# Optimization experiments

Measured on AMD Instinct MI355X. Metric: run time of the kernel, lower is better.

The kernel has to match this reference:

```python
import jax, jax.numpy as jnp
from jax import lax

D_MODEL = 1024
BATCH = 32
SEQ = 256
DEPTH = 4
DEC_BATCH = 2
DEC_SEQ = 2048
PAST_LEN = 512

GRID_W = 64
N_MIXERS = 4
N_ATTN = (DEPTH + 3) // 4
N_SGU = (DEPTH + 2) // 4
N_SCONV = (DEPTH + 1) // 4
N_FOURIER = DEPTH // 4
N_HEADS = 16
N_KV_HEADS = 4
HEAD_DIM = 64
Q_PER_KV = N_HEADS // N_KV_HEADS
WINDOW = 128
BLOCK = 128
ROPE_THETA = 10000.0
SGU_CHUNK = 128
SGU_GROUPS = 8
SGU_GROUP_DIM = D_MODEL // SGU_GROUPS
FOURIER_GROUPS = 8
FOURIER_GROUP_DIM = D_MODEL // FOURIER_GROUPS
CONV_W = 3
D_FF = 2816
EPS = 1e-6
NEG_BIG = -1e30


def rms_norm(x, g):
    xf = x.astype(jnp.float32)
    y = xf * lax.rsqrt(jnp.mean(xf * xf, axis=-1, keepdims=True) + EPS)
    return (y * g.astype(jnp.float32)).astype(x.dtype)


def layer_norm(x, g):
    xf = x.astype(jnp.float32)
    mu = jnp.mean(xf, axis=-1, keepdims=True)
    xc = xf - mu
    y = xc * lax.rsqrt(jnp.mean(xc * xc, axis=-1, keepdims=True) + EPS)
    return (y * g.astype(jnp.float32)).astype(x.dtype)


def modulate(x, g, shift, scale):
    return rms_norm(x, g) * (1 + scale) + shift


def conv3_centred(x, w):
    xp = jnp.pad(x, ((0, 0), (1, 1), (0, 0)))
    return xp[:, :-2] * w[0] + xp[:, 1:-1] * w[1] + xp[:, 2:] * w[2]


def _rotate(x, pos):
    half = x.shape[-1] // 2
    inv = ROPE_THETA ** (-jnp.arange(half, dtype=jnp.float32) / half)
    ang = pos.astype(jnp.float32)[:, None] * inv[None, :]
    cos = jnp.cos(ang)[None, :, None, :]
    sin = jnp.sin(ang)[None, :, None, :]
    x1 = x[..., :half].astype(jnp.float32)
    x2 = x[..., half:].astype(jnp.float32)
    return jnp.concatenate([x1 * cos - x2 * sin, x2 * cos + x1 * sin], axis=-1).astype(x.dtype)


def axial_rope(x):
    t = jnp.arange(x.shape[1])
    row, col = t // GRID_W, t % GRID_W
    h = x.shape[-1] // 2
    return jnp.concatenate([_rotate(x[..., :h], row), _rotate(x[..., h:], col)], axis=-1)


def split_qkv(h, wqkv):
    B, T, _ = h.shape
    qkv = h @ wqkv
    nq, nk = N_HEADS * HEAD_DIM, N_KV_HEADS * HEAD_DIM
    q = qkv[..., :nq].reshape(B, T, N_HEADS, HEAD_DIM)
    k = qkv[..., nq:nq + nk].reshape(B, T, N_KV_HEADS, HEAD_DIM)
    v = qkv[..., nq + nk:].reshape(B, T, N_KV_HEADS, HEAD_DIM)
    return q, k, v


def context_attention(q, k, v, sink):
    B, S = q.shape[:2]
    nq = S // BLOCK
    qb = q.reshape(B, nq, BLOCK, N_KV_HEADS, Q_PER_KV, HEAD_DIM).transpose(1, 0, 2, 3, 4, 5)
    sink_l = sink.astype(jnp.float32).reshape(N_KV_HEADS, Q_PER_KV)[None, :, :, None, None]
    scale = HEAD_DIM ** -0.5

    def one_block(qblk):
        s = jnp.einsum('bqkgd,bskd->bkgqs', qblk, k).astype(jnp.float32) * scale
        s = jnp.concatenate([s, jnp.broadcast_to(sink_l, s.shape[:-1] + (1,))], axis=-1)
        p = jax.nn.softmax(s, axis=-1)[..., :-1].astype(v.dtype)
        return jnp.einsum('bkgqs,bskd->bqkgd', p, v)

    o = lax.map(one_block, qb)
    return o.transpose(1, 0, 2, 3, 4, 5).reshape(B, S, N_HEADS * HEAD_DIM)


def latent_attention(q, k, v, ck, cv, sink):
    B, T = q.shape[:2]
    nb = T // BLOCK
    P = ck.shape[1]
    L = 3 * BLOCK
    qb = q.reshape(B, nb, BLOCK, N_KV_HEADS, Q_PER_KV, HEAD_DIM)

    def band(x):
        xp = jnp.pad(x, ((0, 0), (BLOCK, BLOCK), (0, 0), (0, 0)))
        xp = xp.reshape(B, nb + 2, BLOCK, N_KV_HEADS, HEAD_DIM)
        return jnp.concatenate([xp[:, :-2], xp[:, 1:-1], xp[:, 2:]], axis=2)

    kb, vb = band(k), band(v)
    qpos = jnp.arange(nb)[:, None] * BLOCK + jnp.arange(BLOCK)[None, :]
    kpos = jnp.arange(nb)[:, None] * BLOCK - BLOCK + jnp.arange(L)[None, :]
    rel = kpos[:, None, :] - qpos[:, :, None]
    valid = (jnp.abs(rel) <= WINDOW) & (kpos[:, None, :] >= 0) & (kpos[:, None, :] < T)
    scale = HEAD_DIM ** -0.5
    s_loc = jnp.einsum('bnqkgd,bnskd->bnkgqs', qb, kb).astype(jnp.float32) * scale
    s_loc = jnp.where(valid[None, :, None, None], s_loc, NEG_BIG)
    s_ctx = jnp.einsum('bnqkgd,bskd->bnkgqs', qb, ck).astype(jnp.float32) * scale
    sink_l = sink.astype(jnp.float32).reshape(N_KV_HEADS, Q_PER_KV)[None, None, :, :, None, None]
    s = jnp.concatenate([s_loc, s_ctx, jnp.broadcast_to(sink_l, s_loc.shape[:-1] + (1,))], axis=-1)
    p = jax.nn.softmax(s, axis=-1)
    p_loc = p[..., :L].astype(v.dtype)
    p_ctx = p[..., L:L + P].astype(v.dtype)
    o = (jnp.einsum('bnkgqs,bnskd->bnqkgd', p_loc, vb)
         + jnp.einsum('bnkgqs,bskd->bnqkgd', p_ctx, cv))
    return o.reshape(B, T, N_HEADS * HEAD_DIM)


def attn_mixer_context(h, wqkv, wo, sink):
    q, k, v = split_qkv(h, wqkv)
    return context_attention(q, k, v, sink) @ wo, k, v


def attn_mixer_latent(h, ck, cv, wqkv, wo, sink):
    q, k, v = split_qkv(h, wqkv)
    q, k = axial_rope(q), axial_rope(k)
    return latent_attention(q, k, v, ck, cv, sink) @ wo


def sgu_mixer(h, w_in, ln_g, w_s, b_s, w_out):
    B, T, _ = h.shape
    z = jax.nn.gelu(h @ w_in)
    u, v = z[..., :D_MODEL], z[..., D_MODEL:]
    v = layer_norm(v, ln_g)
    n = T // SGU_CHUNK
    vc = v.reshape(B, n, SGU_CHUNK, SGU_GROUPS, SGU_GROUP_DIM)
    mixed = jnp.einsum('gpr,bnrgc->bnpgc', w_s, vc) + b_s.T[None, None, :, :, None]
    return (u * mixed.reshape(B, T, D_MODEL)) @ w_out


def short_conv_mixer(h, w_in, conv_w, w_out):
    p = h @ w_in
    b, cg, xin = p[..., :D_MODEL], p[..., D_MODEL:2 * D_MODEL], p[..., 2 * D_MODEL:]
    y = conv3_centred(cg * xin, conv_w)
    return (b * y) @ w_out


def fourier_mixer(h, w_out):
    B, T, _ = h.shape
    hg = h.astype(jnp.float32).reshape(B, T, FOURIER_GROUPS, FOURIER_GROUP_DIM)
    f = jnp.fft.fft2(hg, axes=(1, 3), norm='ortho').real
    return f.reshape(B, T, D_MODEL).astype(h.dtype) @ w_out


def conv_ffn(h, w_up, conv_w, w_down):
    a = conv3_centred(h @ w_up, conv_w)
    g, u = a[..., :D_FF], a[..., D_FF:]
    return (jax.nn.silu(g) * u) @ w_down


def setup_inputs(seed: int = 0) -> dict:
    key = jax.random.key(seed)
    ks = jax.random.split(key, 32)
    D = D_MODEL
    qkv_out = (N_HEADS + 2 * N_KV_HEADS) * HEAD_DIM

    def nrm(k, shape, scale):
        return jax.random.normal(k, shape, jnp.float32) * scale

    return {
        'x_prompt': nrm(ks[0], (BATCH, SEQ, D), 1.0),
        'x_sample': nrm(ks[1], (DEC_BATCH, DEC_SEQ, D), 1.0),
        'cache_k': nrm(ks[2], (DEC_BATCH, N_ATTN, PAST_LEN, N_KV_HEADS, HEAD_DIM), 1.0),
        'cache_v': nrm(ks[3], (DEC_BATCH, N_ATTN, PAST_LEN, N_KV_HEADS, HEAD_DIM), 1.0),
        'c': nrm(ks[4], (DEC_BATCH, D), 1.0),
        'c_ctx': nrm(ks[5], (D,), 1.0),
        'ada_w': nrm(ks[6], (DEPTH, D, 6 * D), 0.5 * D ** -0.5),
        'ada_b': nrm(ks[7], (DEPTH, 6 * D), 0.02),
        'norm_mix_g': 1.0 + nrm(ks[8], (DEPTH, D), 0.02),
        'norm_ffn_g': 1.0 + nrm(ks[9], (DEPTH, D), 0.02),
        'final_g': 1.0 + nrm(ks[10], (D,), 0.02),
        'attn_wqkv': nrm(ks[11], (N_ATTN, D, qkv_out), D ** -0.5),
        'attn_wo': nrm(ks[12], (N_ATTN, N_HEADS * HEAD_DIM, D), (N_HEADS * HEAD_DIM) ** -0.5),
        'attn_sink': nrm(ks[13], (N_ATTN, N_HEADS), 0.5),
        'sgu_w_in': nrm(ks[14], (N_SGU, D, 2 * D), D ** -0.5),
        'sgu_ln_g': 1.0 + nrm(ks[15], (N_SGU, D), 0.02),
        'sgu_w_s': nrm(ks[16], (N_SGU, SGU_GROUPS, SGU_CHUNK, SGU_CHUNK), SGU_CHUNK ** -0.5),
        'sgu_b_s': 1.0 + nrm(ks[17], (N_SGU, SGU_GROUPS, SGU_CHUNK), 0.02),
        'sgu_w_out': nrm(ks[18], (N_SGU, D, D), D ** -0.5),
        'sc_w_in': nrm(ks[19], (N_SCONV, D, 3 * D), D ** -0.5),
        'sc_conv': nrm(ks[20], (N_SCONV, CONV_W, D), CONV_W ** -0.5),
        'sc_w_out': nrm(ks[21], (N_SCONV, D, D), D ** -0.5),
        'fn_w_out': nrm(ks[22], (N_FOURIER, D, D), D ** -0.5),
        'ffn_w_up': nrm(ks[23], (DEPTH, D, 2 * D_FF), D ** -0.5),
        'ffn_conv': nrm(ks[24], (DEPTH, CONV_W, 2 * D_FF), CONV_W ** -0.5),
        'ffn_w_down': nrm(ks[25], (DEPTH, D_FF, D), D_FF ** -0.5),
    }


def reference(x_prompt, x_sample, cache_k, cache_v, c, c_ctx, ada_w, ada_b, norm_mix_g,
              norm_ffn_g, final_g, attn_wqkv, attn_wo, attn_sink, sgu_w_in, sgu_ln_g, sgu_w_s,
              sgu_b_s, sgu_w_out, sc_w_in, sc_conv, sc_w_out, fn_w_out, ffn_w_up, ffn_conv,
              ffn_w_down):
    xp, xs = x_prompt, x_sample
    new_k, new_v = [], []
    for l in range(DEPTH):
        kind, j = l % N_MIXERS, l // N_MIXERS
        mod_p = (jax.nn.silu(c_ctx) @ ada_w[l] + ada_b[l])[None, None, :]
        mod_s = (jax.nn.silu(c) @ ada_w[l] + ada_b[l])[:, None, :]
        sh1p, sc1p, g1p, sh2p, sc2p, g2p = jnp.split(mod_p, 6, axis=-1)
        sh1s, sc1s, g1s, sh2s, sc2s, g2s = jnp.split(mod_s, 6, axis=-1)
        hp = modulate(xp, norm_mix_g[l], sh1p, sc1p)
        hs = modulate(xs, norm_mix_g[l], sh1s, sc1s)
        if kind == 0:
            dp, kp, vp = attn_mixer_context(hp, attn_wqkv[j], attn_wo[j], attn_sink[j])
            new_k.append(kp)
            new_v.append(vp)
            ds = attn_mixer_latent(hs, cache_k[:, j], cache_v[:, j], attn_wqkv[j], attn_wo[j],
                                   attn_sink[j])
        elif kind == 1:
            dp = sgu_mixer(hp, sgu_w_in[j], sgu_ln_g[j], sgu_w_s[j], sgu_b_s[j], sgu_w_out[j])
            ds = sgu_mixer(hs, sgu_w_in[j], sgu_ln_g[j], sgu_w_s[j], sgu_b_s[j], sgu_w_out[j])
        elif kind == 2:
            dp = short_conv_mixer(hp, sc_w_in[j], sc_conv[j], sc_w_out[j])
            ds = short_conv_mixer(hs, sc_w_in[j], sc_conv[j], sc_w_out[j])
        else:
            dp = fourier_mixer(hp, fn_w_out[j])
            ds = fourier_mixer(hs, fn_w_out[j])
        xp = xp + g1p * dp
        xs = xs + g1s * ds
        hp = modulate(xp, norm_ffn_g[l], sh2p, sc2p)
        hs = modulate(xs, norm_ffn_g[l], sh2s, sc2s)
        xp = xp + g2p * conv_ffn(hp, ffn_w_up[l], ffn_conv[l], ffn_w_down[l])
        xs = xs + g2s * conv_ffn(hs, ffn_w_up[l], ffn_conv[l], ffn_w_down[l])
    y_prompt = rms_norm(xp, final_g)
    y_sample = rms_norm(xs, final_g)
    new_cache_k = jnp.stack(new_k, axis=1)
    new_cache_v = jnp.stack(new_v, axis=1)
    return (y_prompt, y_sample, new_cache_k, new_cache_v)
```

## Files before the change

### kernel.hip

```cpp
#include <hip/hip_runtime.h>
#include <cstdio>

#define LAS __attribute__((address_space(3)))
#define GAS __attribute__((address_space(1)))
typedef unsigned short bf16_t;
typedef short bf16x8 __attribute__((ext_vector_type(8)));
typedef float f32x4 __attribute__((ext_vector_type(4)));
typedef float f32x2 __attribute__((ext_vector_type(2)));
typedef unsigned u32x4 __attribute__((ext_vector_type(4)));
typedef unsigned u32x2 __attribute__((ext_vector_type(2)));

constexpr int D = 1024, MP = 8192, MS = 4096, M = MP + MS, DFF = 2816, TS = 2048, TP = 256;
constexpr float EPS = 1e-6f;
constexpr int NWAVES = 8;
#ifndef MK_PER_PHASE
#define MK_PER_PHASE 0
#endif
#ifndef MK_PH_LO
#define MK_PH_LO 0
#endif
#ifndef MK_PH_HI
#define MK_PH_HI 21
#endif
#ifndef MK_MASK
// ... 262 lines not shown
typedef const GAS float* cfp_t;
struct Frame {
    LAS unsigned char* lds; int tid, lane, wave, G, blk;
    const __attribute__((address_space(4))) cfp_t* in; float* out; unsigned char* ws;
};
__device__ __forceinline__ void frame_refresh(Frame& F) {
    int ln = pg8::lane_id(); asm volatile("" : "+v"(ln)); F.lane = ln; F.tid = F.wave * 64 + ln;
}
constexpr int RING_BYTES = 131072, XCH_OFF = RING_BYTES  , MISC_OFF = XCH_OFF + 8192 + 320, LDS_BYTES = 147456;
__device__ __forceinline__ int vec_plain(int pm) { return pm < 32 ? 0 : 1 + (pm - 32) / 8; }
__device__ __forceinline__ int vec_conv(int pm) { return pm < 32 ? 0 : 1 + (pm - 32) / 9; }

struct EpiBase {
    unsigned char* ws_; int l, aux;
    __device__ __forceinline__ unsigned char* wsp() const { unsigned long long w = (unsigned long long)ws_; asm volatile("" : "+s"(w)); return (unsigned char*)(GAS unsigned char*)w; }
    __device__ __forceinline__ static const __attribute__((address_space(4))) cfp_t* kargs() { unsigned long long kp = (unsigned long long)__builtin_amdgcn_kernarg_segment_ptr(); asm volatile("" : "+s"(kp)); return (const __attribute__((address_space(4))) cfp_t*)kp; }
    __device__ __forceinline__ static const float* inp(const __attribute__((address_space(4))) cfp_t* ka, int k) { return (const float*)ka[k]; }
    __device__ __forceinline__ static float* outp(const __attribute__((address_space(4))) cfp_t* ka) { return (float*)(GAS float*)ka[26]; }
    __device__ __forceinline__ static LAS float* xch() { extern __shared__ __attribute__((aligned(16))) unsigned char lds_base_[]; return (LAS float*)((LAS unsigned char*)lds_base_ + XCH_OFF); }
};
template <bool FINAL>
struct EpiResNorm : EpiBase {
    static constexpr bool PERM = false;
    __device__ __forceinline__ void operator()(f32x4 (&acc)[2][2][4][2], const Unit& u, int wid, int ) const {
        int lane_ = pg8::lane_id(); asm volatile("" : "+v"(lane_));
        const int lane = lane_, wr = wid >> 2, wc = wid & 3, fr = lane & 15, fq = lane >> 4; (void)wr; (void)wc; (void)fr; (void)fq;
        unsigned char* ws = wsp(); const auto ka = kargs();
        const int isdn = aux & 1, rep = (aux >> 1) & 1, inst = 2 * l + isdn + 8 * rep;
        float* Xr = (float*)(ws + WS_X); float* X = rep ? (float*)(ws + WS_TOTAL) : Xr;
        const float* src0 = (!isdn && l == 0) ? inp(ka, 0) : Xr; const float* src1 = (!isdn && l == 0) ? inp(ka, 1) : Xr + (size_t)MP * D;
        const float* modl = (const float*)(ws + WS_MOD) + l * 3 * 6 * D; const int gate_idx = isdn ? 5 : 2;
        const float* gn = FINAL ? inp(ka, 10) : (isdn ? inp(ka, 8) + (l + 1) * D : inp(ka, 9) + l * D);
        const float* modn = isdn ? modl + 3 * 6 * D : modl; const int sh_idx = isdn ? 0 : 3;
        bf16_t* HN = (bf16_t*)(ws + WS_HN); float* Y = outp(ka);
        float* xs = (float*)(ws + WS_XS) + (size_t)inst * M * 4; unsigned* cnt = (unsigned*)(ws + WS_CTL + CTL_CNT) + inst * 48 * 16; unsigned* tmo = (unsigned*)(ws + WS_CTL + CTL_TMO);
        LAS float* L = xch();
        const int col0 = u.pn * 256 + wc * 32 + 4 * fq, vec = vec_plain(u.pm), tid = wid * 64 + lane;
        const float* gate = modl + vec * 6 * D + gate_idx * D;
        const float* src = u.row0 < MP ? src0 + (size_t)u.row0 * D : src1 + (size_t)(u.row0 - MP) * D;
        LAS float* P = L;
        LAS float* S = L + 1024;
        {
            f32x4 gv[2][2];
#pragma unroll
            for (int bj = 0; bj < 2; ++bj)
#pragma unroll
                for (int n = 0; n < 2; ++n) gv[bj][n] = *(const f32x4*)(gate + col0 + bj * 128 + n * 16);
#pragma unroll
            for (int ai = 0; ai < 2; ++ai)
#pragma unroll
                for (int m = 0; m < 4; ++m) { const int r = ai * 128 + wr * 64 + m * 16 + fr; const float* sp = src + (size_t)r * D + col0; float* xp = X + (size_t)(u.row0 + r) * D + col0; float ss = 0.f;
#pragma unroll
                    for (int bj = 0; bj < 2; ++bj)
#pragma unroll
                        for (int n = 0; n < 2; ++n) { const f32x4 sv = *(const f32x4*)(sp + bj * 128 + n * 16); const f32x4 x1 = sv + gv[bj][n] * acc[ai][bj][m][n]; acc[ai][bj][m][n] = x1;
                            if (!FINAL) *(f32x4*)(xp + bj * 128 + n * 16) = x1; ss += (x1[0] * x1[0] + x1[1] * x1[1]) + (x1[2] * x1[2] + x1[3] * x1[3]); }
                    ss = rows_sum(ss);
                    if (fq == 0) P[r * 4 + wc] = ss;
                    asm volatile("" ::: "memory"); }
        }
        LDS_WAIT(); __builtin_amdgcn_s_barrier(); asm volatile("" ::: "memory");
        if (tid < 256) { const f32x4 p = *(const LAS f32x4*)(P + tid * 4); const float tot = (p[0] + p[1]) + (p[2] + p[3]);
            __hip_atomic_store(xs + (size_t)(u.row0 + tid) * 4 + u.pn, tot, __ATOMIC_RELAXED, __HIP_MEMORY_SCOPE_AGENT); }
        asm volatile("s_waitcnt vmcnt(0)" ::: "memory");
        if (tid < 256 && (tid & 63) == 0) __hip_atomic_fetch_add(cnt + 16 * u.pm, 1u, __ATOMIC_RELAXED, __HIP_MEMORY_SCOPE_AGENT);
        if (tid < 64) { unsigned sp_ = 0;
            while ((unsigned)__builtin_amdgcn_readfirstlane(__hip_atomic_load(cnt + 16 * u.pm, __ATOMIC_RELAXED, __HIP_MEMORY_SCOPE_AGENT)) < 16u) {
                __builtin_amdgcn_s_sleep(1);
                if ((++sp_ & 1023u) == 0u) { if (__hip_atomic_load(tmo, __ATOMIC_RELAXED, __HIP_MEMORY_SCOPE_AGENT)) break; if (sp_ > (1u << 22)) { __hip_atomic_store(tmo, 1u, __ATOMIC_RELAXED, __HIP_MEMORY_SCOPE_AGENT); break; } } }
        }
        asm volatile("s_waitcnt vmcnt(0) lgkmcnt(0)" ::: "memory"); __builtin_amdgcn_s_barrier(); asm volatile("" ::: "memory");
        if (tid < 256) { const float* sl = xs + (size_t)(u.row0 + tid) * 4; float t = 0.f;
#pragma unroll
            for (int k = 0; k < 4; ++k) t += __hip_atomic_load(sl + k, __ATOMIC_RELAXED, __HIP_MEMORY_SCOPE_AGENT);
            S[tid] = rsqrtf(t * (1.f / D) + EPS); }
        LDS_WAIT(); __builtin_amdgcn_s_barrier(); asm volatile("" ::: "memory");
        {
            f32x4 gm[2][2], sh[2][2];
#pragma unroll
            for (int bj = 0; bj < 2; ++bj)
#pragma unroll
                for (int n = 0; n < 2; ++n) { const int c = col0 + bj * 128 + n * 16; gm[bj][n] = *(const f32x4*)(gn + c);
                    if (!FINAL) { const float* mv = modn + vec * 6 * D; gm[bj][n] = gm[bj][n] * (1.f + *(const f32x4*)(mv + (sh_idx + 1) * D + c)); sh[bj][n] = *(const f32x4*)(mv + sh_idx * D + c); } }
#pragma unroll
            for (int ai = 0; ai < 2; ++ai)
#pragma unroll
                for (int m = 0; m < 4; ++m) { const int r = ai * 128 + wr * 64 + m * 16 + fr; const float rs = S[r];
#pragma unroll
                    for (int bj = 0; bj < 2; ++bj)
#pragma unroll
                        for (int n = 0; n < 2; ++n) { const int c = col0 + bj * 128 + n * 16;
                            if (FINAL) { *(f32x4*)(Y + (size_t)(u.row0 + r) * D + c) = acc[ai][bj][m][n] * rs * gm[bj][n]; }
// ... 218 lines not shown
        const int part = u.pm & 1, ch0 = (u.pm >> 1) * 256, tok0 = u.pn * 256;
        bf16_t* base; int T, t0;
        if (tok0 < MP) { T = TP; base = YT + (size_t)(tok0 / TP) * D * 2 * TP; t0 = 0; }
        else { T = TS; base = YT + (size_t)32 * D * 2 * TP + (size_t)((tok0 - MP) / TS) * D * 2 * TS; t0 = (tok0 - MP) % TS; }
        const int c0 = wc * 32 + 8 * fq;
#pragma unroll
        for (int ai = 0; ai < 2; ++ai)
#pragma unroll
            for (int m = 0; m < 4; ++m) { bf16_t* rowp = base + (size_t)(ch0 + ai * 128 + wr * 64 + m * 16 + fr) * 2 * T + part * T + t0 + c0;
#pragma unroll
                for (int bj = 0; bj < 2; ++bj) { const f32x4 v0 = acc[ai][bj][m][0], v1 = acc[ai][bj][m][1];
                    u32x4 w; w.x = cvt_pk_bf16(v0[0], v0[1]); w.y = cvt_pk_bf16(v0[2], v0[3]); w.z = cvt_pk_bf16(v1[0], v1[1]); w.w = cvt_pk_bf16(v1[2], v1[3]);
                    *(u32x4*)(rowp + bj * 128) = w; } }
    }
};
struct OrderFn1 {
    int G, c; const char* A1; const char* H;
    __device__ __forceinline__ bool next(int i, Unit& u) const {
        const int L = i * G + c; if (L >= 384) return false;
        u.pm = L & 7; u.pn = L >> 3; u.row0 = 0; u.a = A1 + (size_t)(u.pm & 1) * 256 * 256 * 2; u.b = H + (size_t)u.pn * 256 * D * 2 + (size_t)(u.pm >> 1) * 512; return true; }
};
struct OrderFn2 {
    int c; int samp; const char* A2; const char* YT;
    __device__ __forceinline__ bool next(int i, Unit& u) const {
        if (i > 0) return false;
        if (samp) { if (c >= 64) return false; const int b = c >> 5, tm = (c >> 2) & 7; u.pm = tm; u.pn = c & 3; u.row0 = MP + b * TS + 256 * tm;
            u.a = A2 + (size_t)tm * 256 * 2 * TS * 2; u.b = YT + (size_t)32 * D * 2 * TP * 2 + (size_t)b * D * 2 * TS * 2 + (size_t)u.pn * 256 * 2 * TS * 2; return true; }
        if (c < 64 || c >= 192) return false; const int j = c - 64, s = j >> 2; u.pm = 0; u.pn = j & 3; u.row0 = s * TP;
        u.a = A2; u.b = YT + (size_t)s * D * 2 * TP * 2 + (size_t)u.pn * 256 * 2 * TP * 2; return true; }
};

__device__ __forceinline__ void p0_transpose_item(const float* W, int K, int N, bf16_t* WT, int drow0, LAS float* scr, int kb, int n0, int lane) {
    const int k0 = 64 * kb;
#pragma unroll 8
    for (int i = 0; i < 32; ++i) { const int kk = 2 * i + (lane >> 5); scr[kk * 33 + (lane & 31)] = W[(size_t)(k0 + kk) * N + n0 + (lane & 31)]; }
    LDS_WAIT(); asm volatile("" ::: "memory");
    const int c = lane & 7;
#pragma unroll
    for (int j = 0; j < 4; ++j) { const int n = (lane >> 3) + 8 * j; const LAS float* s = scr + (8 * c) * 33 + n;
        u32x4 o; o.x = pk2(s[0 * 33], s[1 * 33]); o.y = pk2(s[2 * 33], s[3 * 33]); o.z = pk2(s[4 * 33], s[5 * 33]); o.w = pk2(s[6 * 33], s[7 * 33]);
        *(u32x4*)(WT + (size_t)(drow0 + n) * K + k0 + 8 * c) = o; }
    LDS_WAIT(); asm volatile("" ::: "memory");
}
__device__ __forceinline__ int map_plain(int n) { return n; }
__device__ __forceinline__ int map_up(int n) { return n < DFF ? 256 * (n >> 7) + (n & 127) : 256 * ((n - DFF) >> 7) + 128 + ((n - DFF) & 127); }
__device__ __forceinline__ int map_sc(int n) {
    if (n < D) return (3 * (n >> 8) + 2) * 256 + (n & 255);
    const int x = n >= 2 * D, ch = n - D - x * D; return (3 * (ch >> 8) + ((ch >> 7) & 1)) * 256 + x * 128 + (ch & 127);
}
__device__ __forceinline__ void p0_tjob(int& it, int NGW, LAS float* scr, int lane, const float* W, bf16_t* WT, int K, int N, int map) {
    const int nblk = N / 32, nitems = (K / 64) * nblk;
    for (; it < nitems; it += NGW) { const int kb = it / nblk, n0 = (it % nblk) * 32; const int dr = map == 0 ? n0 : (map == 1 ? map_up(n0) : map_sc(n0));
        p0_transpose_item(W, K, N, WT, dr, scr, kb, n0, lane); }
    it -= nitems;
}
__device__ __forceinline__ void p0_prologue(Frame& F) {
    unsigned char* ws = F.ws;
    {
        LAS float* scr = (LAS float*)(F.lds + F.wave * 16384);
        const int gw = F.blk * NWAVES + F.wave, NGW = F.G * NWAVES;
        int it = gw;
        p0_tjob(it, NGW, scr, F.lane, ((const float*)F.in[11]), (bf16_t*)(ws + WS_WQKV), D, 1536, 0);
        p0_tjob(it, NGW, scr, F.lane, ((const float*)F.in[12]), (bf16_t*)(ws + WS_WO), D, D, 0);
        p0_tjob(it, NGW, scr, F.lane, ((const float*)F.in[14]), (bf16_t*)(ws + WS_WSGI), D, 2048, 0);
        p0_tjob(it, NGW, scr, F.lane, ((const float*)F.in[18]), (bf16_t*)(ws + WS_WSGO), D, D, 0);
        p0_tjob(it, NGW, scr, F.lane, ((const float*)F.in[19]), (bf16_t*)(ws + WS_WSCI), D, 3072, 2);
        p0_tjob(it, NGW, scr, F.lane, ((const float*)F.in[21]), (bf16_t*)(ws + WS_WSCO), D, D, 0);
        p0_tjob(it, NGW, scr, F.lane, ((const float*)F.in[22]), (bf16_t*)(ws + WS_WFNO), D, D, 0);
#pragma unroll 1
        for (int l = 0; l < 4; ++l) p0_tjob(it, NGW, scr, F.lane, ((const float*)F.in[23]) + (size_t)l * D * 2 * DFF, (bf16_t*)(ws + WS_WUP + l * WUP_BYTES), D, 2 * DFF, 1);
#pragma unroll 1
        for (int l = 0; l < 4; ++l) p0_tjob(it, NGW, scr, F.lane, ((const float*)F.in[25]) + (size_t)l * DFF * D, (bf16_t*)(ws + WS_WDN + l * WDN_BYTES), DFF, D, 0);
    }
    __syncthreads();
    {
        LAS float* sv = (LAS float*)F.lds;
        LAS float* red = sv + 3 * D;
        for (int i = F.tid; i < D; i += 512) { const float a = ((const float*)F.in[5])[i], b = ((const float*)F.in[4])[i], d = ((const float*)F.in[4])[D + i];
            sv[i] = a / (1.f + expf(-a)); sv[D + i] = b / (1.f + expf(-b)); sv[2 * D + i] = d / (1.f + expf(-d)); }
        __syncthreads();
        float* MODp = (float*)(ws + WS_MOD);
        const int kg = F.tid >> 3, cq = F.tid & 7;
        for (int it = F.blk; it < 768; it += F.G) {
            const int l = it / 192, n0 = (it % 192) * 32;
            const float* w = ((const float*)F.in[6]) + (size_t)l * D * 6 * D + n0 + 4 * cq;
            f32x4 a0 = {0, 0, 0, 0}, a1 = a0, a2 = a0;
#pragma unroll 4
            for (int k = kg; k < D; k += 64) { const f32x4 wv = *(const f32x4*)(w + (size_t)k * 6 * D); a0 += sv[k] * wv; a1 += sv[D + k] * wv; a2 += sv[2 * D + k] * wv; }
            *(LAS f32x4*)(red + (kg * 3 + 0) * 32 + 4 * cq) = a0; *(LAS f32x4*)(red + (kg * 3 + 1) * 32 + 4 * cq) = a1; *(LAS f32x4*)(red + (kg * 3 + 2) * 32 + 4 * cq) = a2;
            __syncthreads();
            if (F.tid < 96) { const int v = F.tid >> 5, cc = F.tid & 31; float s = 0.f;
                for (int g = 0; g < 64; ++g) s += red[(g * 3 + v) * 32 + cc];
                MODp[(l * 3 + v) * 6 * D + n0 + cc] = s + ((const float*)F.in[7])[l * 6 * D + n0 + cc]; }
            __syncthreads();
        }
    }
    {
        const size_t gt = (size_t)F.blk * 512 + F.tid, NGT = (size_t)F.G * 512;
        bf16_t* CK = (bf16_t*)(ws + WS_CK); bf16_t* CVT = (bf16_t*)(ws + WS_CVT); bf16_t* WSb = (bf16_t*)(ws + WS_WS);
        for (size_t i = gt; i < 2 * 512 * 256; i += NGT) { CK[i] = (bf16_t)f2bf(((const float*)F.in[2])[i]);
            const int d = i & 63, kvh = (i >> 6) & 3, j = (i >> 8) & 511, b = i >> 17; CVT[((size_t)(b * 4 + kvh) * 64 + d) * 512 + j] = (bf16_t)f2bf(((const float*)F.in[3])[i]); }
        for (size_t i = gt; i < 8 * 128 * 128; i += NGT) WSb[i] = (bf16_t)f2bf(((const float*)F.in[16])[i]);
        float* rope = (float*)(ws + WS_ROPE);
        for (size_t i = gt; i < 1024; i += NGT) { const int pos = i >> 4, fi = i & 15; const float ang = (float)pos * powf(10000.f, -(float)fi / 16.f); rope[i] = cosf(ang); rope[1024 + i] = sinf(ang); }
        bf16_t* A1 = (bf16_t*)(ws + WS_A1);
        for (size_t i = gt; i < 2 * 256 * 256; i += NGT) { const int part = i >> 16, r = (i >> 8) & 255, k = i & 255; float v = 0.f;
            if ((r >> 7) == (k >> 7)) { const float a = 2.f * (float)(((r & 127) * (k & 127)) & 127) / 128.f; v = (part ? sinpif(a) : cospif(a)) * 0.08838834764831845f; }
            A1[i] = (bf16_t)f2bf(v); }
        bf16_t* A2P = (bf16_t*)(ws + WS_A2P);
        for (size_t i = gt; i < 256 * 512; i += NGT) { const int tp = i >> 9, k = i & 511, t = k & 255; const float a = 2.f * (float)((tp * t) & 255) / 256.f;
            A2P[i] = (bf16_t)f2bf((k < 256 ? cospif(a) : -sinpif(a)) * 0.0625f); }
        bf16_t* A2S = (bf16_t*)(ws + WS_A2S);
        for (size_t i = gt; i < (size_t)2048 * 4096; i += NGT) { const int tp = i >> 12, k = i & 4095, t = k & 2047; const float a = 2.f * (float)((tp * t) & 2047) / 2048.f;
            A2S[i] = (bf16_t)f2bf((k < 2048 ? cospif(a) : -sinpif(a)) * 0.022097086912079608f); }
    }
}

__device__ __forceinline__ void norm_phase(Frame& F, const float* src0, const float* src1, const float* g, const float* modl, int sh_idx, bf16_t* H) {
    const int gw = F.blk * NWAVES + F.wave, NGW = F.G * NWAVES;
    f32x4 gv[4];
#pragma unroll
    for (int j = 0; j < 4; ++j) gv[j] = *(const f32x4*)(g + 256 * j + 4 * F.lane);
    for (int row = gw; row < M; row += NGW) {
        const float* xr = row < MP ? src0 + (size_t)row * D : src1 + (size_t)(row - MP) * D;
        const float* mv = modl + (row < MP ? 0 : 1 + (row - MP) / TS) * 6 * D;
        f32x4 v[4]; float s = 0.f;
#pragma unroll
        for (int j = 0; j < 4; ++j) { v[j] = *(const f32x4*)(xr + 256 * j + 4 * F.lane); s += (v[j][0] * v[j][0] + v[j][1] * v[j][1]) + (v[j][2] * v[j][2] + v[j][3] * v[j][3]); }
        const float r = rsqrtf(wave_sum(s) * (1.f / D) + EPS);
#pragma unroll
        for (int j = 0; j < 4; ++j) { const f32x4 sh = *(const f32x4*)(mv + sh_idx * D + 256 * j + 4 * F.lane), sc = *(const f32x4*)(mv + (sh_idx + 1) * D + 256 * j + 4 * F.lane);
            const f32x4 o = v[j] * r * gv[j] * (1.f + sc) + sh;
            u32x2 w; w.x = pk2(o[0], o[1]); w.y = pk2(o[2], o[3]); *(u32x2*)(H + (size_t)row * D + 256 * j + 4 * F.lane) = w; }
    }
}
__device__ __forceinline__ void final_phase(Frame& F, const float* X, const float* g, float* out) {
    const int gw = F.blk * NWAVES + F.wave, NGW = F.G * NWAVES;
    f32x4 gv[4];
#pragma unroll
    for (int j = 0; j < 4; ++j) gv[j] = *(const f32x4*)(g + 256 * j + 4 * F.lane);
    for (int row = gw; row < M; row += NGW) {
        const float* xr = X + (size_t)row * D; f32x4 v[4]; float s = 0.f;
#pragma unroll
        for (int j = 0; j < 4; ++j) { v[j] = *(const f32x4*)(xr + 256 * j + 4 * F.lane); s += (v[j][0] * v[j][0] + v[j][1] * v[j][1]) + (v[j][2] * v[j][2] + v[j][3] * v[j][3]); }
        const float r = rsqrtf(wave_sum(s) * (1.f / D) + EPS);
#pragma unroll
        for (int j = 0; j < 4; ++j) *(f32x4*)(out + (size_t)row * D + 256 * j + 4 * F.lane) = v[j] * r * gv[j];
// ... 136 lines not shown
    const int wave0 = __builtin_amdgcn_readfirstlane((int)threadIdx.x >> 6);
    F.wave = wave0; F.lane = pg8::lane_id(); F.tid = wave0 * 64 + F.lane;
    const int grid0 = gridDim.x, blk0 = blockIdx.x; F.G = grid0; F.blk = blk0;
    F.in = (const __attribute__((address_space(4))) cfp_t*)__builtin_amdgcn_kernarg_segment_ptr();
    F.out = args.out; F.ws = args.ws;
    unsigned char* ws = args.ws;
    volatile LAS unsigned* MISC = (volatile LAS unsigned*)(F.lds + MISC_OFF);
    if (F.tid < 32) MISC[F.tid] = 0u;
    __syncthreads();
    const int lo = args.ph_lo, hi = args.ph_hi;
    XcdBarrier bar; bar.bar = (unsigned*)(ws + WS_CTL); bar.x = 0; bar.st = nullptr;
    if (hi - lo > 1) bar = xcd_barrier_post((unsigned*)(ws + WS_CTL), MISC + 8, F.tid == 0);
    LAS float* XCH = (LAS float*)(F.lds + XCH_OFF);
#define CASE_BEGIN() { int b_ = blk0, w_ = wave0, g_ = grid0; asm volatile("" : "+s"(b_), "+s"(w_), "+s"(g_)); F.blk = b_; F.wave = w_; F.G = g_; } frame_refresh(F); unsigned long long ws_ = (unsigned long long)args.ws, in_ = (unsigned long long)__builtin_amdgcn_kernarg_segment_ptr(); asm volatile("" : "+s"(ws_), "+s"(in_)); \
        unsigned char* ws = (unsigned char*)(GAS unsigned char*)ws_; F.ws = ws; F.in = (const __attribute__((address_space(4))) cfp_t*)in_; \
        float* X = (float*)(ws + WS_X); bf16_t* H = (bf16_t*)(ws + WS_H); bf16_t* H2 = (bf16_t*)(ws + WS_H2); bf16_t* HN = (bf16_t*)(ws + WS_HN); (void)HN; \
        const float* modl = (const float*)(ws + WS_MOD) + l * 3 * 6 * D; const float* xs0 = l == 0 ? ((const float*)F.in[0]) : X; const float* xs1 = l == 0 ? ((const float*)F.in[1]) : X + (size_t)MP * D; \
        (void)X; (void)H; (void)H2; (void)modl; (void)xs0; (void)xs1
#pragma unroll 1
    for (int ph = lo; ph < hi; ++ph) {
        int l = 0, kind;
        if (ph == 0) kind = 0; else if (ph == 1) kind = 1;
        else { l = ph < 7 ? 0 : ph < 12 ? 1 : ph < 16 ? 2 : 3; const int j = ph - (l == 0 ? 2 : l == 1 ? 7 : l == 2 ? 12 : 16), n = l == 2 ? 1 : 2;
            kind = j < n ? (l == 0 ? 2 + j : l == 1 ? 4 + j : l == 2 ? 6 : 7 + j) : j == n ? 9 : j == n + 1 ? 10 : 11; }
        const int reps = (kind == MK_REP_KIND) ? 1 + MK_REP_N : 1;
#pragma unroll 1
        for (int rep = 0; rep < reps; ++rep) {
        if (rep > 0) xcd_barrier(bar, wave0 == 0 && pg8::lane_id() == 0);
        switch (kind) {
        case 0: if (EN(0)) { CASE_BEGIN(); p0_prologue(F); } break;
        case 1: if (EN(1)) { CASE_BEGIN(); norm_phase(F, xs0, xs1, ((const float*)F.in[8]), modl, 0, HN); } break;
        case 2: if (EN(2)) { CASE_BEGIN(); Order<48, 6, 0, D, D> S; S.init(F.G, F.blk, HN, ws + WS_WQKV);
                EpiQKV E{{ws, l, 0}};
                pg8::gemm_phase<D, D, D / 64>(F.lds, S, E, F.wave); } break;
        case 3: if (EN(3)) { CASE_BEGIN(); attn_phase(F, (const bf16_t*)(ws + WS_Q), (const bf16_t*)(ws + WS_KB), (const bf16_t*)(ws + WS_VT), (const bf16_t*)(ws + WS_CK), (const bf16_t*)(ws + WS_CVT), ((const float*)F.in[13]), H); } break;
        case 4: if (EN(4)) { CASE_BEGIN(); Order<48, 8, 0, D, D> S; S.init(F.G, F.blk, HN, ws + WS_WSGI);
                EpiSgu E{{ws, l, 0}};
                pg8::gemm_phase<D, D, D / 64>(F.lds, S, E, F.wave); } break;
        case 5: if (EN(5)) { CASE_BEGIN(); sgu_phase(F, (const bf16_t*)(ws + WS_U), (const bf16_t*)(ws + WS_V), (const f32x2*)(ws + WS_STATS), ((const float*)F.in[15]), (const bf16_t*)(ws + WS_WS), ((const float*)F.in[17]), H); } break;
        case 6: if (EN(6)) { CASE_BEGIN(); OrderSc S{F.blk, (const char*)HN, (const char*)(ws + WS_WSCI)};
                EpiSc E{{ws, l, F.blk}};
                pg8::gemm_phase<D, D, D / 64>(F.lds, S, E, F.wave); } break;
        case 7: if (EN(7)) { CASE_BEGIN(); OrderFn1 S{F.G, F.blk, (const char*)(ws + WS_A1), (const char*)HN};
                EpiFn1 E{{ws, l, 0}};
                pg8::gemm_phase<256, D, 4>(F.lds, S, E, F.wave); } break;
        case 8: if (EN(8)) { CASE_BEGIN(); EpiBf16 E{{ws, l, 0}};
                if (F.blk < 64) { OrderFn2 S{F.blk, 1, (const char*)(ws + WS_A2S), (const char*)(ws + WS_YT)}; pg8::gemm_phase<2 * TS, 2 * TS, 2 * TS / 64>(F.lds, S, E, F.wave); }
                else { OrderFn2 S{F.blk, 0, (const char*)(ws + WS_A2P), (const char*)(ws + WS_YT)}; pg8::gemm_phase<2 * TP, 2 * TP, 2 * TP / 64>(F.lds, S, E, F.wave); } } break;
        case 9: if (EN(9)) { CASE_BEGIN(); const bf16_t* mix_in = l == 2 ? H2 : H;
                const bf16_t* wout = (const bf16_t*)(ws + (l == 0 ? WS_WO : l == 1 ? WS_WSGO : l == 2 ? WS_WSCO : WS_WFNO));
                Order<48, 4, 0, D, D> S; S.init(F.G, F.blk, mix_in, wout);
                EpiResNorm<false> E{{ws, l, rep ? 2 : 0}};
                pg8::gemm_phase<D, D, D / 64>(F.lds, S, E, F.wave); } break;
        case 10: if (EN(11)) { CASE_BEGIN(); Order<50, 22, 1, D, D> S; S.init(F.G, F.blk, HN, ws + WS_WUP + l * WUP_BYTES);
                EpiUp E{{ws, l, 0}};
                pg8::gemm_phase<D, D, D / 64>(F.lds, S, E, F.wave); } break;
        default: if (EN(12)) { CASE_BEGIN(); Order<48, 4, 0, DFF, DFF> S; S.init(F.G, F.blk, ws + WS_ACT, ws + WS_WDN + l * WDN_BYTES);
                if (l < 3) { EpiResNorm<false> E{{ws, l, 1 | (rep ? 2 : 0)}}; pg8::gemm_phase<DFF, DFF, DFF / 64>(F.lds, S, E, F.wave); }
                else { EpiResNorm<true> E{{ws, l, 1 | (rep ? 2 : 0)}}; pg8::gemm_phase<DFF, DFF, DFF / 64>(F.lds, S, E, F.wave); } } break;
        }
        }
        if (ph + 1 < hi) xcd_barrier(bar, wave0 == 0 && pg8::lane_id() == 0);
    }
}

extern "C" void kernel_launch(void* const* d_in, const int* in_sizes, int n_in, void* d_out, int out_size, void* d_ws, size_t ws_size, hipStream_t stream) {
    static int grid = 0;
    if (grid == 0) {
        if (n_in != 26 || ws_size < WS_TOTAL + (MK_REP_N ? (size_t)M * D * 4 : 0)) { fprintf(stderr, "kernel_launch: unexpected n_in %d / ws %zu (need %zu)\n", n_in, ws_size, (size_t)WS_TOTAL); grid = -1; return; }
        int dev = 0, cus = 0;
        if (hipGetDevice(&dev) != hipSuccess || hipDeviceGetAttribute(&cus, hipDeviceAttributeMultiprocessorCount, dev) != hipSuccess) { grid = -1; return; }
        if (hipFuncSetAttribute((const void*)mk_fwd, hipFuncAttributeMaxDynamicSharedMemorySize, LDS_BYTES) != hipSuccess) { fprintf(stderr, "kernel_launch: hipFuncSetAttribute failed\n"); grid = -1; return; }
        (void)hipGetLastError();
        grid = cus;
    }
    if (grid < 0) return;
    (void)hipMemsetAsync((char*)d_ws + WS_CTL, 0, CTL_ZERO_BYTES, stream);
    Args a{};
    for (int i = 0; i < 26; ++i) a.in[i] = (const float*)d_in[i];
    a.out = (float*)d_out; a.ws = (unsigned char*)d_ws;
#if MK_PER_PHASE
    for (int p = MK_PH_LO; p < MK_PH_HI; ++p) { a.ph_lo = p; a.ph_hi = p + 1; hipLaunchKernelGGL(mk_fwd, dim3(grid), dim3(NWAVES * 64), LDS_BYTES, stream, a); }
#else
    a.ph_lo = MK_PH_LO; a.ph_hi = MK_PH_HI;
    hipLaunchKernelGGL(mk_fwd, dim3(grid), dim3(NWAVES * 64), LDS_BYTES, stream, a);
#endif
}
```

Before: 1.794 ms.

## Spread per-layer weight conversion across phases and batch residual loads

The prologue now converts only layer 0 weights. Conversion of each later layer's weights and Fourier tables is deferred into earlier phases (QKV, SGU-in and short-conv GEMMs), run on blocks beyond the ones the GEMM needs, so it overlaps with compute instead of serialising up front. Other changes: the A2S DFT table is built from an LDS lookup table with packed 16-byte stores, the transpose loads use vectorized f32x4 reads, and the residual epilogue issues all source loads before computing to expose memory parallelism. The repeat path also redirects HN and Y into extra workspace, which needs a larger workspace check. The risk is that deferred conversion races with consumers, or that the idle blocks it relies on are busy.

```diff
diff --git a/kernel.hip b/kernel.hip
--- a/kernel.hip
+++ b/kernel.hip
@@ -318,7 +318,7 @@
         const float* modl = (const float*)(ws + WS_MOD) + l * 3 * 6 * D; const int gate_idx = isdn ? 5 : 2;
         const float* gn = FINAL ? inp(ka, 10) : (isdn ? inp(ka, 8) + (l + 1) * D : inp(ka, 9) + l * D);
         const float* modn = isdn ? modl + 3 * 6 * D : modl; const int sh_idx = isdn ? 0 : 3;
-        bf16_t* HN = (bf16_t*)(ws + WS_HN); float* Y = outp(ka);
+        bf16_t* HN = (bf16_t*)(ws + (rep ? WS_TOTAL + 48 * MiB : WS_HN)); float* Y = rep ? (float*)(ws + WS_TOTAL) : outp(ka);
         float* xs = (float*)(ws + WS_XS) + (size_t)inst * M * 4; unsigned* cnt = (unsigned*)(ws + WS_CTL + CTL_CNT) + inst * 48 * 16; unsigned* tmo = (unsigned*)(ws + WS_CTL + CTL_TMO);
         LAS float* L = xch();
         const int col0 = u.pn * 256 + wc * 32 + 4 * fq, vec = vec_plain(u.pm), tid = wid * 64 + lane;
@@ -333,17 +333,24 @@
 #pragma unroll
                 for (int n = 0; n < 2; ++n) gv[bj][n] = *(const f32x4*)(gate + col0 + bj * 128 + n * 16);
 #pragma unroll
-            for (int ai = 0; ai < 2; ++ai)
-#pragma unroll
-                for (int m = 0; m < 4; ++m) { const int r = ai * 128 + wr * 64 + m * 16 + fr; const float* sp = src + (size_t)r * D + col0; float* xp = X + (size_t)(u.row0 + r) * D + col0; float ss = 0.f;
+            for (int ai = 0; ai < 2; ++ai) {
+                f32x4 sv[4][2][2];
+#pragma unroll
+                for (int m = 0; m < 4; ++m) { const float* sp = src + (size_t)(ai * 128 + wr * 64 + m * 16 + fr) * D + col0;
 #pragma unroll
                     for (int bj = 0; bj < 2; ++bj)
 #pragma unroll
-                        for (int n = 0; n < 2; ++n) { const f32x4 sv = *(const f32x4*)(sp + bj * 128 + n * 16); const f32x4 x1 = sv + gv[bj][n] * acc[ai][bj][m][n]; acc[ai][bj][m][n] = x1;
+                        for (int n = 0; n < 2; ++n) sv[m][bj][n] = *(const f32x4*)(sp + bj * 128 + n * 16); }
+#pragma unroll
+                for (int m = 0; m < 4; ++m) { const int r = ai * 128 + wr * 64 + m * 16 + fr; float* xp = X + (size_t)(u.row0 + r) * D + col0; float ss = 0.f;
+#pragma unroll
+                    for (int bj = 0; bj < 2; ++bj)
+#pragma unroll
+                        for (int n = 0; n < 2; ++n) { const f32x4 x1 = sv[m][bj][n] + gv[bj][n] * acc[ai][bj][m][n]; acc[ai][bj][m][n] = x1;
                             if (!FINAL) *(f32x4*)(xp + bj * 128 + n * 16) = x1; ss += (x1[0] * x1[0] + x1[1] * x1[1]) + (x1[2] * x1[2] + x1[3] * x1[3]); }
                     ss = rows_sum(ss);
-                    if (fq == 0) P[r * 4 + wc] = ss;
-                    asm volatile("" ::: "memory"); }
+                    if (fq == 0) P[r * 4 + wc] = ss; }
+                asm volatile("" ::: "memory"); }
         }
         LDS_WAIT(); __builtin_amdgcn_s_barrier(); asm volatile("" ::: "memory");
         if (tid < 256) { const f32x4 p = *(const LAS f32x4*)(P + tid * 4); const float tot = (p[0] + p[1]) + (p[2] + p[3]);
@@ -628,8 +635,11 @@
 
 __device__ __forceinline__ void p0_transpose_item(const float* W, int K, int N, bf16_t* WT, int drow0, LAS float* scr, int kb, int n0, int lane) {
     const int k0 = 64 * kb;
-#pragma unroll 8
-    for (int i = 0; i < 32; ++i) { const int kk = 2 * i + (lane >> 5); scr[kk * 33 + (lane & 31)] = W[(size_t)(k0 + kk) * N + n0 + (lane & 31)]; }
+    f32x4 v[8];
+#pragma unroll
+    for (int i = 0; i < 8; ++i) v[i] = *(const f32x4*)(W + (size_t)(k0 + 8 * i + (lane >> 3)) * N + n0 + 4 * (lane & 7));
+#pragma unroll
+    for (int i = 0; i < 8; ++i) { LAS float* d = scr + (8 * i + (lane >> 3)) * 33 + 4 * (lane & 7); d[0] = v[i][0]; d[1] = v[i][1]; d[2] = v[i][2]; d[3] = v[i][3]; }
     LDS_WAIT(); asm volatile("" ::: "memory");
     const int c = lane & 7;
 #pragma unroll
@@ -650,24 +660,46 @@
         p0_transpose_item(W, K, N, WT, dr, scr, kb, n0, lane); }
     it -= nitems;
 }
+__device__ __forceinline__ void convert_layer(Frame& F, int l, int b0, int nb) {
+    unsigned char* ws = F.ws;
+    LAS float* scr = (LAS float*)(F.lds + F.wave * 16384);
+    const int gw = (F.blk - b0) * NWAVES + F.wave, NGW = nb * NWAVES;
+    int it = gw;
+    if (l == 0) { p0_tjob(it, NGW, scr, F.lane, ((const float*)F.in[11]), (bf16_t*)(ws + WS_WQKV), D, 1536, 0);
+        p0_tjob(it, NGW, scr, F.lane, ((const float*)F.in[12]), (bf16_t*)(ws + WS_WO), D, D, 0); }
+    else if (l == 1) { p0_tjob(it, NGW, scr, F.lane, ((const float*)F.in[14]), (bf16_t*)(ws + WS_WSGI), D, 2048, 0);
+        p0_tjob(it, NGW, scr, F.lane, ((const float*)F.in[18]), (bf16_t*)(ws + WS_WSGO), D, D, 0); }
+    else if (l == 2) { p0_tjob(it, NGW, scr, F.lane, ((const float*)F.in[19]), (bf16_t*)(ws + WS_WSCI), D, 3072, 2);
+        p0_tjob(it, NGW, scr, F.lane, ((const float*)F.in[21]), (bf16_t*)(ws + WS_WSCO), D, D, 0); }
+    else p0_tjob(it, NGW, scr, F.lane, ((const float*)F.in[22]), (bf16_t*)(ws + WS_WFNO), D, D, 0);
+    p0_tjob(it, NGW, scr, F.lane, ((const float*)F.in[23]) + (size_t)l * D * 2 * DFF, (bf16_t*)(ws + WS_WUP + l * WUP_BYTES), D, 2 * DFF, 1);
+    p0_tjob(it, NGW, scr, F.lane, ((const float*)F.in[25]) + (size_t)l * DFF * D, (bf16_t*)(ws + WS_WDN + l * WDN_BYTES), DFF, D, 0);
+    const size_t gt = (size_t)(F.blk - b0) * 512 + F.tid, NGT = (size_t)nb * 512;
+    if (l == 1) { bf16_t* WSb = (bf16_t*)(ws + WS_WS); for (size_t i = gt; i < 8 * 128 * 128; i += NGT) WSb[i] = (bf16_t)f2bf(((const float*)F.in[16])[i]); }
+    if (l == 3) {
+        bf16_t* A1 = (bf16_t*)(ws + WS_A1);
+        for (size_t i = gt; i < 2 * 256 * 256; i += NGT) { const int part = i >> 16, r = (i >> 8) & 255, k = i & 255; float v = 0.f;
+            if ((r >> 7) == (k >> 7)) { const float a = 2.f * (float)(((r & 127) * (k & 127)) & 127) / 128.f; v = (part ? sinpif(a) : cospif(a)) * 0.08838834764831845f; }
+            A1[i] = (bf16_t)f2bf(v); }
+        bf16_t* A2P = (bf16_t*)(ws + WS_A2P);
+        for (size_t i = gt; i < 256 * 512; i += NGT) { const int tp = i >> 9, k = i & 511, t = k & 255; const float a = 2.f * (float)((tp * t) & 255) / 256.f;
+            A2P[i] = (bf16_t)f2bf((k < 256 ? cospif(a) : -sinpif(a)) * 0.0625f); }
+        __syncthreads();
+        LAS bf16_t* tab = (LAS bf16_t*)F.lds;
+        for (int j = F.tid; j < 2048; j += 512) { const float a = 2.f * (float)j / 2048.f; tab[j] = (bf16_t)f2bf(cospif(a) * 0.022097086912079608f); tab[2048 + j] = (bf16_t)f2bf(-sinpif(a) * 0.022097086912079608f); }
+        __syncthreads();
+        bf16_t* A2S = (bf16_t*)(ws + WS_A2S);
+        for (size_t i8 = gt; i8 < (size_t)2048 * 4096 / 8; i8 += NGT) { const int tp = (int)(i8 >> 9), k0 = (int)(i8 & 511) * 8, part = k0 >> 11, t0 = k0 & 2047;
+            unsigned w[4];
+#pragma unroll
+            for (int e = 0; e < 4; ++e) { const unsigned lo = tab[part * 2048 + ((tp * (t0 + 2 * e)) & 2047)], hi = tab[part * 2048 + ((tp * (t0 + 2 * e + 1)) & 2047)]; w[e] = lo | (hi << 16); }
+            *(u32x4*)(A2S + i8 * 8) = (u32x4){w[0], w[1], w[2], w[3]}; }
+        __syncthreads();
+    }
+}
 __device__ __forceinline__ void p0_prologue(Frame& F) {
     unsigned char* ws = F.ws;
-    {
-        LAS float* scr = (LAS float*)(F.lds + F.wave * 16384);
-        const int gw = F.blk * NWAVES + F.wave, NGW = F.G * NWAVES;
-        int it = gw;
-        p0_tjob(it, NGW, scr, F.lane, ((const float*)F.in[11]), (bf16_t*)(ws + WS_WQKV), D, 1536, 0);
-        p0_tjob(it, NGW, scr, F.lane, ((const float*)F.in[12]), (bf16_t*)(ws + WS_WO), D, D, 0);
-        p0_tjob(it, NGW, scr, F.lane, ((const float*)F.in[14]), (bf16_t*)(ws + WS_WSGI), D, 2048, 0);
-        p0_tjob(it, NGW, scr, F.lane, ((const float*)F.in[18]), (bf16_t*)(ws + WS_WSGO), D, D, 0);
-        p0_tjob(it, NGW, scr, F.lane, ((const float*)F.in[19]), (bf16_t*)(ws + WS_WSCI), D, 3072, 2);
-        p0_tjob(it, NGW, scr, F.lane, ((const float*)F.in[21]), (bf16_t*)(ws + WS_WSCO), D, D, 0);
-        p0_tjob(it, NGW, scr, F.lane, ((const float*)F.in[22]), (bf16_t*)(ws + WS_WFNO), D, D, 0);
-#pragma unroll 1
-        for (int l = 0; l < 4; ++l) p0_tjob(it, NGW, scr, F.lane, ((const float*)F.in[23]) + (size_t)l * D * 2 * DFF, (bf16_t*)(ws + WS_WUP + l * WUP_BYTES), D, 2 * DFF, 1);
-#pragma unroll 1
-        for (int l = 0; l < 4; ++l) p0_tjob(it, NGW, scr, F.lane, ((const float*)F.in[25]) + (size_t)l * DFF * D, (bf16_t*)(ws + WS_WDN + l * WDN_BYTES), DFF, D, 0);
-    }
+    convert_layer(F, 0, 0, F.G);
     __syncthreads();
     {
         LAS float* sv = (LAS float*)F.lds;
@@ -693,22 +725,11 @@
     }
     {
         const size_t gt = (size_t)F.blk * 512 + F.tid, NGT = (size_t)F.G * 512;
-        bf16_t* CK = (bf16_t*)(ws + WS_CK); bf16_t* CVT = (bf16_t*)(ws + WS_CVT); bf16_t* WSb = (bf16_t*)(ws + WS_WS);
+        bf16_t* CK = (bf16_t*)(ws + WS_CK); bf16_t* CVT = (bf16_t*)(ws + WS_CVT);
         for (size_t i = gt; i < 2 * 512 * 256; i += NGT) { CK[i] = (bf16_t)f2bf(((const float*)F.in[2])[i]);
             const int d = i & 63, kvh = (i >> 6) & 3, j = (i >> 8) & 511, b = i >> 17; CVT[((size_t)(b * 4 + kvh) * 64 + d) * 512 + j] = (bf16_t)f2bf(((const float*)F.in[3])[i]); }
-        for (size_t i = gt; i < 8 * 128 * 128; i += NGT) WSb[i] = (bf16_t)f2bf(((const float*)F.in[16])[i]);
         float* rope = (float*)(ws + WS_ROPE);
         for (size_t i = gt; i < 1024; i += NGT) { const int pos = i >> 4, fi = i & 15; const float ang = (float)pos * powf(10000.f, -(float)fi / 16.f); rope[i] = cosf(ang); rope[1024 + i] = sinf(ang); }
-        bf16_t* A1 = (bf16_t*)(ws + WS_A1);
-        for (size_t i = gt; i < 2 * 256 * 256; i += NGT) { const int part = i >> 16, r = (i >> 8) & 255, k = i & 255; float v = 0.f;
-            if ((r >> 7) == (k >> 7)) { const float a = 2.f * (float)(((r & 127) * (k & 127)) & 127) / 128.f; v = (part ? sinpif(a) : cospif(a)) * 0.08838834764831845f; }
-            A1[i] = (bf16_t)f2bf(v); }
-        bf16_t* A2P = (bf16_t*)(ws + WS_A2P);
-        for (size_t i = gt; i < 256 * 512; i += NGT) { const int tp = i >> 9, k = i & 511, t = k & 255; const float a = 2.f * (float)((tp * t) & 255) / 256.f;
-            A2P[i] = (bf16_t)f2bf((k < 256 ? cospif(a) : -sinpif(a)) * 0.0625f); }
-        bf16_t* A2S = (bf16_t*)(ws + WS_A2S);
-        for (size_t i = gt; i < (size_t)2048 * 4096; i += NGT) { const int tp = i >> 12, k = i & 4095, t = k & 2047; const float a = 2.f * (float)((tp * t) & 2047) / 2048.f;
-            A2S[i] = (bf16_t)f2bf((k < 2048 ? cospif(a) : -sinpif(a)) * 0.022097086912079608f); }
     }
 }
 
@@ -911,15 +932,18 @@
         case 1: if (EN(1)) { CASE_BEGIN(); norm_phase(F, xs0, xs1, ((const float*)F.in[8]), modl, 0, HN); } break;
         case 2: if (EN(2)) { CASE_BEGIN(); Order<48, 6, 0, D, D> S; S.init(F.G, F.blk, HN, ws + WS_WQKV);
                 EpiQKV E{{ws, l, 0}};
-                pg8::gemm_phase<D, D, D / 64>(F.lds, S, E, F.wave); } break;
+                pg8::gemm_phase<D, D, D / 64>(F.lds, S, E, F.wave);
+                if (rep == 0 && F.blk >= 32) convert_layer(F, 1, 32, F.G - 32); } break;
         case 3: if (EN(3)) { CASE_BEGIN(); attn_phase(F, (const bf16_t*)(ws + WS_Q), (const bf16_t*)(ws + WS_KB), (const bf16_t*)(ws + WS_VT), (const bf16_t*)(ws + WS_CK), (const bf16_t*)(ws + WS_CVT), ((const float*)F.in[13]), H); } break;
         case 4: if (EN(4)) { CASE_BEGIN(); Order<48, 8, 0, D, D> S; S.init(F.G, F.blk, HN, ws + WS_WSGI);
                 EpiSgu E{{ws, l, 0}};
-                pg8::gemm_phase<D, D, D / 64>(F.lds, S, E, F.wave); } break;
+                pg8::gemm_phase<D, D, D / 64>(F.lds, S, E, F.wave);
+                if (rep == 0 && F.blk >= 128) convert_layer(F, 2, 128, F.G - 128); } break;
         case 5: if (EN(5)) { CASE_BEGIN(); sgu_phase(F, (const bf16_t*)(ws + WS_U), (const bf16_t*)(ws + WS_V), (const f32x2*)(ws + WS_STATS), ((const float*)F.in[15]), (const bf16_t*)(ws + WS_WS), ((const float*)F.in[17]), H); } break;
         case 6: if (EN(6)) { CASE_BEGIN(); OrderSc S{F.blk, (const char*)HN, (const char*)(ws + WS_WSCI)};
                 EpiSc E{{ws, l, F.blk}};
-                pg8::gemm_phase<D, D, D / 64>(F.lds, S, E, F.wave); } break;
+                pg8::gemm_phase<D, D, D / 64>(F.lds, S, E, F.wave);
+                if (rep == 0 && F.blk >= 200) convert_layer(F, 3, 200, F.G - 200); } break;
         case 7: if (EN(7)) { CASE_BEGIN(); OrderFn1 S{F.G, F.blk, (const char*)(ws + WS_A1), (const char*)HN};
                 EpiFn1 E{{ws, l, 0}};
                 pg8::gemm_phase<256, D, 4>(F.lds, S, E, F.wave); } break;
@@ -946,7 +970,7 @@
 extern "C" void kernel_launch(void* const* d_in, const int* in_sizes, int n_in, void* d_out, int out_size, void* d_ws, size_t ws_size, hipStream_t stream) {
     static int grid = 0;
     if (grid == 0) {
-        if (n_in != 26 || ws_size < WS_TOTAL + (MK_REP_N ? (size_t)M * D * 4 : 0)) { fprintf(stderr, "kernel_launch: unexpected n_in %d / ws %zu (need %zu)\n", n_in, ws_size, (size_t)WS_TOTAL); grid = -1; return; }
+        if (n_in != 26 || ws_size < WS_TOTAL + (MK_REP_N ? (size_t)73 * MiB : 0)) { fprintf(stderr, "kernel_launch: unexpected n_in %d / ws %zu (need %zu)\n", n_in, ws_size, (size_t)WS_TOTAL); grid = -1; return; }
         int dev = 0, cus = 0;
         if (hipGetDevice(&dev) != hipSuccess || hipDeviceGetAttribute(&cus, hipDeviceAttributeMultiprocessorCount, dev) != hipSuccess) { grid = -1; return; }
         if (hipFuncSetAttribute((const void*)mk_fwd, hipFuncAttributeMaxDynamicSharedMemorySize, LDS_BYTES) != hipSuccess) { fprintf(stderr, "kernel_launch: hipFuncSetAttribute failed\n"); grid = -1; return; }
```

Result: faster. 1.740 ms (-3.0%).
